# Kernel optimization log

Hardware: AMD Instinct MI355X
Metric: run time of the kernel (lower is better)

## Reference

```python
import jax, jax.numpy as jnp
from jax import lax
import numpy as np

D_MODEL = 1024
BATCH = 4
SEQ = 4096
DEPTH = 4

N_META = 16
BLOCK = 128
PAD = (-N_META) % BLOCK
EPS = 1e-6
NEG_INF = -1e30

MLA_HEADS = 4
MLA_NOPE = 64
MLA_ROPE = 32
MLA_V = 64
MLA_Q_RANK = 256
MLA_KV_RANK = 128
ROPE_THETA = 10000.0

RW_HEADS = 4
RW_HEAD = 64
RW_W = RW_HEADS * RW_HEAD
RW_DECAY_LORA = 64
RW_A_LORA = 64
RW_G_LORA = 128
RW_GN_EPS = 64e-5
RW_IN = 3 * RW_W + RW_DECAY_LORA + RW_A_LORA + RW_G_LORA
RW_SPLITS = [RW_W, 2 * RW_W, 3 * RW_W, 3 * RW_W + RW_DECAY_LORA, 3 * RW_W + RW_DECAY_LORA + RW_A_LORA]

SB_HEADS = 4
SB_HEAD = 64
SB_W = SB_HEADS * SB_HEAD

GLA_HEADS = 4
GLA_DK = 32
GLA_DV = 64
GLA_GATE_LORA = 16
GLA_TAU = 16.0
GLA_QK = GLA_HEADS * GLA_DK
GLA_W = GLA_HEADS * GLA_DV
GLA_IN = 2 * GLA_QK + GLA_W + GLA_GATE_LORA + GLA_W
GLA_SPLITS = [GLA_QK, 2 * GLA_QK, 2 * GLA_QK + GLA_W, 2 * GLA_QK + GLA_W + GLA_GATE_LORA]

N_BRANCH = 4
BRANCH_W = 256
IN_SIZES = [MLA_Q_RANK, MLA_KV_RANK, MLA_ROPE, RW_IN, 3 * SB_W, GLA_IN, N_BRANCH * D_MODEL]
IN_SPLITS = [int(s) for s in np.cumsum(IN_SIZES)[:-1]]
IN_TOTAL = int(sum(IN_SIZES))

D_FF = 2816
CONV_W = 3


def rmsnorm(x, g):
    xf = x.astype(jnp.float32)
    y = xf * lax.rsqrt(jnp.mean(xf * xf, axis=-1, keepdims=True) + EPS)
    return (y * g).astype(x.dtype)


def shift(t):
    return jnp.pad(t[:, :-1], ((0, 0), (1, 0), (0, 0)))


def pad_front(t):
    return jnp.pad(t, ((0, 0), (PAD, 0)) + ((0, 0),) * (t.ndim - 2))


def rope(x, pos):
    half = x.shape[-1] // 2
    freqs = ROPE_THETA ** (-jnp.arange(half, dtype=jnp.float32) / half)
    ang = pos.astype(jnp.float32)[:, None] * freqs[None, :]
    cos = jnp.cos(ang)[None, :, None, :]
    sin = jnp.sin(ang)[None, :, None, :]
    x1, x2 = x[..., :half], x[..., half:]
    return jnp.concatenate([x1 * cos - x2 * sin, x1 * sin + x2 * cos], axis=-1).astype(x.dtype)


def sweep_blocks(weights_fn, q, k, v):
    B, Lp, H, dk = q.shape
    nb = Lp // BLOCK
    scale = dk ** -0.5
    k_pos = jnp.arange(Lp)[None, :]
    qb = q.reshape(B, nb, BLOCK, H, dk).swapaxes(0, 1)

    def one(args):
        q_blk, i = args
        z = jnp.einsum('bqhd,bkhd->bhqk', q_blk, k).astype(jnp.float32) * scale
        q_pos = (i * BLOCK + jnp.arange(BLOCK))[:, None]
        w = weights_fn(z, q_pos, k_pos)
        return jnp.einsum('bhqk,bkhd->bqhd', w.astype(v.dtype), v)

    out = lax.map(one, (qb, jnp.arange(nb)))
    return out.swapaxes(0, 1).reshape(B, Lp, H, v.shape[-1])


def softmax_weights(z, q_pos, k_pos):
    mask = (k_pos <= q_pos) & (k_pos >= PAD)
    return jax.nn.softmax(jnp.where(mask, z, NEG_INF), axis=-1)


def stick_breaking_weights(z, q_pos, k_pos):
    mask = (k_pos < q_pos) & (k_pos >= PAD)
    log_keep = jnp.where(mask, jax.nn.log_sigmoid(-z), 0.0)
    log_later = lax.cumsum(log_keep, axis=3, reverse=True) - log_keep
    return jnp.where(mask, jnp.exp(jax.nn.log_sigmoid(z) + log_later), 0.0)


def gla_chunked(q, k, v, log_a):
    B, Lp, H, dk = q.shape
    dv = v.shape[-1]
    nc = Lp // BLOCK

    def chunks(t):
        return t.astype(jnp.float32).reshape(B, nc, BLOCK, H, t.shape[-1]).transpose(1, 0, 3, 2, 4)

    causal = jnp.tril(jnp.ones((BLOCK, BLOCK), dtype=bool))[:, :, None]

    def step(S, inp):
        qc, kc, vc, gc = inp
        b = jnp.cumsum(gc, axis=2)
        inter = jnp.einsum('bhik,bhkv->bhiv', qc * jnp.exp(b), S)
        rel = jnp.exp(jnp.where(causal, b[:, :, :, None, :] - b[:, :, None, :, :], NEG_INF))
        scores = jnp.einsum('bhik,bhisk->bhis', qc, rel * kc[:, :, None, :, :])
        intra = jnp.einsum('bhis,bhsv->bhiv', scores, vc)
        b_end = b[:, :, -1:, :]
        S = S * jnp.exp(b_end[:, :, 0, :, None]) + jnp.einsum('bhsk,bhsv->bhkv', kc * jnp.exp(b_end - b), vc)
        return S, inter + intra

    S0 = jnp.zeros((B, H, dk, dv), jnp.float32)
    _, o = lax.scan(step, S0, (chunks(q), chunks(k), chunks(v), chunks(log_a)))
    return o.transpose(1, 0, 3, 2, 4).reshape(B, Lp, H, dv).astype(v.dtype)


def mla_branch(cq, ckv, kr, pos, q_norm, w_uq, kv_norm, w_ukv):
    B, L, _ = cq.shape
    q = (rmsnorm(cq, q_norm) @ w_uq).reshape(B, L, MLA_HEADS, MLA_NOPE + MLA_ROPE)
    kv = (rmsnorm(ckv, kv_norm) @ w_ukv).reshape(B, L, MLA_HEADS, MLA_NOPE + MLA_V)
    k_rope = jnp.broadcast_to(rope(kr[:, :, None, :], pos), (B, L, MLA_HEADS, MLA_ROPE))
    q = jnp.concatenate([q[..., :MLA_NOPE], rope(q[..., MLA_NOPE:], pos)], axis=-1)
    k = jnp.concatenate([kv[..., :MLA_NOPE], k_rope], axis=-1)
    v = kv[..., MLA_NOPE:]
    o = sweep_blocks(softmax_weights, pad_front(q), pad_front(k), pad_front(v))[:, PAD:]
    return o.reshape(B, L, MLA_HEADS * MLA_V)


def rwkv7_branch(z_rw, mu, w0, w2, a0, a2, g2, k_k, k_a, r_k, ln_w, ln_b):
    B, L, _ = z_rw.shape
    z = z_rw + (shift(z_rw) - z_rw) * mu
    r, k, v, wl, al, gl = jnp.split(z, RW_SPLITS, axis=-1)
    w = -jax.nn.softplus(-(w0 + jnp.tanh(wl) @ w2)) - 0.5
    decay = jnp.exp(-jnp.exp(w.astype(jnp.float32)))
    a = jax.nn.sigmoid(a0 + al @ a2)
    g = jax.nn.sigmoid(gl) @ g2

    def heads(t):
        return t.astype(jnp.float32).reshape(B, L, RW_HEADS, RW_HEAD)

    kk = heads(k * k_k)
    kk = kk / jnp.maximum(jnp.linalg.norm(kk, axis=-1, keepdims=True), 1e-12)
    a = heads(a)
    k = heads(k) * (1.0 + (a - 1.0) * k_a.astype(jnp.float32).reshape(RW_HEADS, RW_HEAD))
    r, v, decay = heads(r), heads(v), heads(decay)

    def step(S, inp):
        r_t, w_t, k_t, v_t, kk_t, a_t = inp
        s_kk = jnp.einsum('bhvk,bhk->bhv', S, kk_t)
        S = S * w_t[:, :, None, :] - s_kk[..., None] * (kk_t * a_t)[:, :, None, :] + v_t[..., None] * k_t[:, :, None, :]
        return S, jnp.einsum('bhvk,bhk->bhv', S, r_t)

    tm = lambda t: t.swapaxes(0, 1)
    S0 = jnp.zeros((B, RW_HEADS, RW_HEAD, RW_HEAD), jnp.float32)
    _, y = lax.scan(step, S0, (tm(r), tm(decay), tm(k), tm(v), tm(kk), tm(a)))
    y = tm(y)
    mean = jnp.mean(y, axis=-1, keepdims=True)
    var = jnp.var(y, axis=-1, keepdims=True)
    y = (y - mean) * lax.rsqrt(var + RW_GN_EPS)
    y = y * ln_w.reshape(RW_HEADS, RW_HEAD) + ln_b.reshape(RW_HEADS, RW_HEAD)
    y = y + jnp.sum(r * k * r_k, axis=-1, keepdims=True) * v
    return (y.reshape(B, L, RW_W) * g).astype(z_rw.dtype)


def stick_breaking_branch(z_sb):
    B, L, _ = z_sb.shape
    q, k, v = [t.reshape(B, L, SB_HEADS, SB_HEAD) for t in jnp.split(z_sb, 3, axis=-1)]
    o = sweep_blocks(stick_breaking_weights, pad_front(q), pad_front(k), pad_front(v))[:, PAD:]
    return o.reshape(B, L, SB_W)


def gla_branch(z_gla, a2, a_b, norm_g):
    B, L, _ = z_gla.shape
    q, k, v, al, r = jnp.split(z_gla, GLA_SPLITS, axis=-1)
    q = q.reshape(B, L, GLA_HEADS, GLA_DK) * GLA_DK ** -0.5
    k = k.reshape(B, L, GLA_HEADS, GLA_DK)
    v = v.reshape(B, L, GLA_HEADS, GLA_DV)
    log_a = (jax.nn.log_sigmoid((al @ a2 + a_b).astype(jnp.float32)) / GLA_TAU).reshape(B, L, GLA_HEADS, GLA_DK)
    o = gla_chunked(pad_front(q), pad_front(k), pad_front(v), pad_front(log_a))[:, PAD:]
    o = rmsnorm(o, norm_g.reshape(GLA_HEADS, GLA_DV))
    return o.reshape(B, L, GLA_W) * jax.nn.silu(r)


def token_mixing(n, pos, w_in, mla_q_norm, mla_w_uq, mla_kv_norm, mla_w_ukv,
                 rw_mu, rw_w0, rw_w2, rw_a0, rw_a2, rw_g2, rw_k_k, rw_k_a, rw_r_k, rw_ln_w, rw_ln_b,
                 gla_a2, gla_a_b, gla_norm, gate_b, w_branch, w_out):
    B, L, _ = n.shape
    cq, ckv, kr, z_rw, z_sb, z_gla, gate_logits = jnp.split(n @ w_in, IN_SPLITS, axis=-1)
    y_mla = mla_branch(cq, ckv, kr, pos, mla_q_norm, mla_w_uq, mla_kv_norm, mla_w_ukv)
    y_rw = rwkv7_branch(z_rw, rw_mu, rw_w0, rw_w2, rw_a0, rw_a2, rw_g2, rw_k_k, rw_k_a, rw_r_k, rw_ln_w, rw_ln_b)
    y_sb = stick_breaking_branch(z_sb)
    y_gla = gla_branch(z_gla, gla_a2, gla_a_b, gla_norm)
    y = jnp.stack([y_mla, y_rw, y_sb, y_gla], axis=2)
    branch = jnp.einsum('blnc,ncd->blnd', y, w_branch)
    gates = jax.nn.sigmoid(gate_logits.reshape(B, L, N_BRANCH, D_MODEL) + gate_b)
    return jnp.sum(gates * branch, axis=2) @ w_out


def conv_ffn(n, w_ffn_in, conv_w, conv_b, w_ffn_out):
    L = n.shape[1]
    a, u = jnp.split(n @ w_ffn_in, 2, axis=-1)
    a_pad = jnp.pad(a, ((0, 0), (CONV_W - 1, 0), (0, 0)))
    a = conv_b + sum(a_pad[:, j:j + L] * conv_w[j] for j in range(CONV_W))
    return (jax.nn.silu(a) * u) @ w_ffn_out


def setup_inputs(seed: int = 0) -> dict:
    key = jax.random.key(seed)
    ks = iter(jax.random.split(key, 40))

    def nrm(shape, scale):
        return scale * jax.random.normal(next(ks), shape, jnp.float32)

    def gain(shape):
        return 1.0 + nrm(shape, 0.02)

    return {
        "x": nrm((BATCH, SEQ, D_MODEL), 1.0),
        "meta_tokens": nrm((N_META, D_MODEL), 1.0),
        "norm_mix": gain((DEPTH, D_MODEL)),
        "w_in": nrm((DEPTH, D_MODEL, IN_TOTAL), D_MODEL ** -0.5),
        "mla_q_norm": gain((DEPTH, MLA_Q_RANK)),
        "mla_w_uq": nrm((DEPTH, MLA_Q_RANK, MLA_HEADS * (MLA_NOPE + MLA_ROPE)), MLA_Q_RANK ** -0.5),
        "mla_kv_norm": gain((DEPTH, MLA_KV_RANK)),
        "mla_w_ukv": nrm((DEPTH, MLA_KV_RANK, MLA_HEADS * (MLA_NOPE + MLA_V)), MLA_KV_RANK ** -0.5),
        "rw_mu": jax.random.uniform(next(ks), (DEPTH, RW_IN), jnp.float32),
        "rw_w0": nrm((DEPTH, RW_W), 0.5),
        "rw_w2": nrm((DEPTH, RW_DECAY_LORA, RW_W), RW_DECAY_LORA ** -0.5),
        "rw_a0": nrm((DEPTH, RW_W), 0.1),
        "rw_a2": nrm((DEPTH, RW_A_LORA, RW_W), RW_A_LORA ** -0.5),
        "rw_g2": nrm((DEPTH, RW_G_LORA, RW_W), RW_G_LORA ** -0.5),
        "rw_k_k": 0.85 + nrm((DEPTH, RW_W), 0.02),
# ... rest of the reference not shown
```

## Files before the change

kernel.hip:

```cpp
#include <hip/hip_runtime.h>
#include <hip/hip_cooperative_groups.h>
#include <stdint.h>
#include <stdio.h>
namespace cg = cooperative_groups;

#define DI __device__ __forceinline__
typedef unsigned short bf16_t;
typedef short bf16x8 __attribute__((ext_vector_type(8)));
typedef short s16x4 __attribute__((ext_vector_type(4)));
typedef float f32x16 __attribute__((ext_vector_type(16)));

constexpr int D = 1024, NBATCH = 4, SEQ = 4096, LTOK = 4112, PADF = 112, LP = 4224, M = NBATCH * LP;
constexpr int ZLD = 3072;
constexpr int ZC_CQ = 0, ZC_CKV = 256, ZC_KR = 384, ZC_RW = 416, ZC_SB = 1440, ZC_GLA = 2208;
constexpr int INTOT = 7088, GATE0 = 2992, DFF = 2816, MH = M / 2;

constexpr size_t al256(size_t x) { return (x + 255) & ~(size_t)255; }
constexpr size_t OFF_CTR = 0;
constexpr size_t OFF_H = 1024;
constexpr size_t OFF_NB = OFF_H + (size_t)M * D * 4;
constexpr size_t OFF_Y = OFF_NB + (size_t)M * D * 2;
constexpr size_t OFF_W = OFF_Y + (size_t)M * D * 2;
constexpr size_t W_WIN = 0;
constexpr size_t W_UQ = W_WIN + (size_t)INTOT * 1024 * 2;
constexpr size_t W_UKV = W_UQ + (size_t)384 * 256 * 2;
constexpr size_t W_BR = W_UKV + (size_t)512 * 128 * 2;
constexpr size_t W_OUT = W_BR + (size_t)4 * 1024 * 256 * 2;
constexpr size_t W_FIN = W_OUT + (size_t)1024 * 1024 * 2;
constexpr size_t W_FOUT = W_FIN + (size_t)5632 * 1024 * 2;
constexpr size_t W_END = W_FOUT + (size_t)1024 * DFF * 2;
constexpr size_t OFF_S = al256(OFF_W + W_END);
constexpr size_t S_Z = 0;
constexpr size_t S_CQN = S_Z + (size_t)M * ZLD * 2;
constexpr size_t S_CKVN = S_CQN + (size_t)M * 256 * 2;
constexpr size_t S_QM = S_CKVN + (size_t)M * 128 * 2;
constexpr size_t S_KM = S_QM + (size_t)M * 384 * 2;
constexpr size_t S_VTM = S_KM + (size_t)M * 384 * 2;
constexpr size_t S_VTS = S_VTM + (size_t)16 * 64 * LP * 2;
constexpr size_t S_RWA = S_VTS + (size_t)16 * 64 * LP * 2;
constexpr size_t S_RWB = S_RWA + (size_t)M * 256 * 4;
constexpr size_t S_RWG = S_RWB + (size_t)M * 1280 * 2;
constexpr size_t S_RWBON = S_RWG + (size_t)M * 256 * 2;
constexpr size_t S_GLA = S_RWBON + (size_t)M * 4 * 4;
constexpr size_t S_RWRAW = S_GLA + (size_t)M * 128 * 4;
constexpr size_t S_GLRAW = S_RWRAW + (size_t)M * 256 * 4;
constexpr size_t S_END = S_GLRAW + (size_t)M * 256 * 4;
constexpr size_t S_GATES = 0;
constexpr size_t S_MERGED = S_GATES + (size_t)M * 4096 * 2;
static_assert(S_MERGED + (size_t)M * 1024 * 2 <= S_END, "merged must fit");
constexpr size_t S_AU = 0;
constexpr size_t S_ACT = S_AU + (size_t)MH * 5632 * 2;
constexpr size_t WS_NEED = OFF_S + S_END;

struct Params { const float* in[31]; float* out; char* ws; };
#ifndef PHMASK
#define PHMASK 0xffffffffu
#endif
#define PH(b) if constexpr ((PHMASK >> (b)) & 1u)
constexpr int NTHR = 512, DYN_LDS = 131072;

DI int otid() { int t = threadIdx.x; asm volatile("" : "+v"(t)); return t; }
DI int obid() { int t = blockIdx.x; asm volatile("" : "+s"(t)); return t; }
DI float bf2f(bf16_t v) { return __uint_as_float(((unsigned)v) << 16); }
DI bf16_t f2bf(float f) { unsigned u = __float_as_uint(f); u += 0x7fffu + ((u >> 16) & 1u); return (bf16_t)(u >> 16); }
DI unsigned pack2(float a, float b) { return (unsigned)f2bf(a) | ((unsigned)f2bf(b) << 16); }
DI float wsum(float x) { x += __shfl_xor(x, 32); x += __shfl_xor(x, 16); x += __shfl_xor(x, 8); x += __shfl_xor(x, 4); x += __shfl_xor(x, 2); x += __shfl_xor(x, 1); return x; }
template <int CTRL> DI float dppf(float x) { return __int_as_float(__builtin_amdgcn_update_dpp(0, __float_as_int(x), CTRL, 0xf, 0xf, true)); }
DI float red16(float x) { x += dppf<0xB1>(x); x += dppf<0x4E>(x); x += dppf<0x141>(x); x += dppf<0x140>(x); return x; }
DI float sigmoidf_(float x) { return 1.0f / (1.0f + __expf(-x)); }
DI float softplusf_(float x) { return fmaxf(x, 0.f) + __logf(1.0f + __expf(-fabsf(x))); }
DI float tanhf_(float x) { return 1.0f - 2.0f / (1.0f + __expf(2.0f * x)); }
DI void rope_sc(int tok, int i, float& s, float& c) {
    float fr = exp2f(-(float)i * (13.287712379549449f / 16.0f));
    float ang = (float)tok * fr;
    double rv = (double)ang * 0.15915494309189535;
    rv -= floor(rv);
    float f = (float)rv;
    s = __builtin_amdgcn_sinf(f); c = __builtin_amdgcn_cosf(f);
}
#define MFMA(a, b, c) __builtin_amdgcn_mfma_f32_32x32x16_bf16((a), (b), (c), 0, 0, 0)

namespace pg8 {
// ... 238 lines not shown
    static constexpr bool PERM = true, AFTER_DRAIN = false;
    bf16_t* O; int ldc; const float* bias;
    __device__ __forceinline__ void operator()(const f32x4 (&acc)[2][2][4][2], const Unit& u, int wr, int wc, int fr, int fq) const {
        const int row0 = u.pm * BM + wr * 64 + fr, col0 = u.pn * BM + wc * 32 + 8 * fq;
        f32x4 bv[2][2];
#pragma unroll
        for (int bj = 0; bj < 2; ++bj)
#pragma unroll
            for (int n = 0; n < 2; ++n) bv[bj][n] = *(const f32x4*)(bias + col0 + bj * HALF + 4 * n);
#pragma unroll
        for (int ai = 0; ai < 2; ++ai)
#pragma unroll
            for (int m = 0; m < 4; ++m) { bf16_t* rowp = O + (size_t)(row0 + ai * HALF + m * 16) * ldc + col0;
#pragma unroll
                for (int bj = 0; bj < 2; ++bj) { f32x4 v0 = acc[ai][bj][m][0] + bv[bj][0], v1 = acc[ai][bj][m][1] + bv[bj][1];
#pragma unroll
                    for (int e = 0; e < 4; ++e) { v0[e] = 1.0f / (1.0f + __expf(-v0[e])); v1[e] = 1.0f / (1.0f + __expf(-v1[e])); }
                    u32x4 w; w.x = cvt_pk_bf16(v0[0], v0[1]); w.y = cvt_pk_bf16(v0[2], v0[3]); w.z = cvt_pk_bf16(v1[0], v1[1]); w.w = cvt_pk_bf16(v1[2], v1[3]);
                    *(u32x4*)(rowp + bj * HALF) = w; } }
    }
};
struct EpiResid {
    static constexpr bool PERM = true, AFTER_DRAIN = false;
    float* h; int row_off;
    __device__ __forceinline__ void operator()(const f32x4 (&acc)[2][2][4][2], const Unit& u, int wr, int wc, int fr, int fq) const {
        const int row0 = row_off + u.pm * BM + wr * 64 + fr, col0 = u.pn * BM + wc * 32 + 8 * fq;
#pragma unroll
        for (int ai = 0; ai < 2; ++ai)
#pragma unroll
            for (int m = 0; m < 4; ++m) { const int R = row0 + ai * HALF + m * 16;
                if (R % LP >= PADF) { float* rowp = h + (size_t)R * 1024 + col0;
#pragma unroll
                    for (int bj = 0; bj < 2; ++bj) { f32x4* p0 = (f32x4*)(rowp + bj * HALF); f32x4* p1 = p0 + 1;
                        const f32x4 o0 = *p0, o1 = *p1; *p0 = o0 + acc[ai][bj][m][0]; *p1 = o1 + acc[ai][bj][m][1]; } } }
    }
};
}
DI void convT(const float* __restrict__ W, int K, int N, bf16_t* __restrict__ Wt, int gtid, int gthreads) {
    const int K8 = K >> 3; const long total = (long)N * K8;
    for (long u = gtid; u < total; u += gthreads) {
        const int n = (int)(u % N), k8 = (int)(u / N);
        const float* src = W + (size_t)(k8 * 8) * N + n;
        float v[8];
#pragma unroll
        for (int j = 0; j < 8; ++j) v[j] = src[(size_t)j * N];
        uint4 o; o.x = pack2(v[0], v[1]); o.y = pack2(v[2], v[3]); o.z = pack2(v[4], v[5]); o.w = pack2(v[6], v[7]);
        *(uint4*)(Wt + (size_t)n * K + k8 * 8) = o;
    }
}

DI void phase_norm(int mode, const Params& p, float* h, const float* __restrict__ g, bf16_t* nb) {
    const int lane = otid() & 63, wv = otid() >> 6;
    for (int R = obid() * 8 + wv; R < M; R += gridDim.x * 8) {
        const int b = R / LP, pos = R % LP;
        const float* src = h + (size_t)R * D; bool zero = false;
        if (mode == 1) { if (pos < PADF) zero = true; else if (pos < 128) src = p.in[1] + (size_t)(pos - PADF) * D; else src = p.in[0] + ((size_t)b * SEQ + pos - 128) * D; }
        if (mode == 2 && pos < 128) continue;
        float4 v[4]; float ss = 0.f;
#pragma unroll
        for (int i = 0; i < 4; ++i) {
// ... 245 lines not shown
        for (int mt = 0; mt < 2; ++mt)
#pragma unroll
            for (int s2 = 0; s2 < 2; ++s2) O[mt] = MFMA(vf[mt][s2], pb[s2], O[mt]);
    }
    float inv = 1.0f;
    if (!SB) { const float lt = lrun + __shfl_xor(lrun, 32); inv = 1.0f / lt; }
    bf16_t* yrow = y + (size_t)(b * LP + qpos) * 1024 + ycol0 + h * 64;
#pragma unroll
    for (int mt = 0; mt < 2; ++mt)
#pragma unroll
        for (int g = 0; g < 4; ++g) {
            uint2 w; w.x = pack2(O[mt][4 * g] * inv, O[mt][4 * g + 1] * inv); w.y = pack2(O[mt][4 * g + 2] * inv, O[mt][4 * g + 3] * inv);
            *(uint2*)(yrow + mt * 32 + 8 * g + 4 * hh) = w;
        }
}

DI void rwkv_item(int item, char* S, float* lds) {
    const float* rwA = (const float*)(S + S_RWA); const bf16_t* rwB = (const bf16_t*)(S + S_RWB); float* raw = (float*)(S + S_RWRAW);
    const int bh = item >> 1, rg = item & 1, b = bh >> 2, h = bh & 3;
    const int tid = otid(), lane = tid & 63, wave = tid >> 6, part = lane & 15, rowl = wave * 4 + (lane >> 4);
    float* vecb = lds;
    float* vb = lds + 2 * 5120;
    const size_t Rb = (size_t)b * LP + PADF;
    float4 st[3]; float sv;
    auto gload = [&](int c) {
#pragma unroll
        for (int i = 0; i < 3; ++i) {
            const int idx = tid + 512 * i, step = idx / 80, rem = idx % 80, vec = rem >> 4, c4 = rem & 15;
            const size_t R = Rb + c * 16 + step;
            if (idx >= 1280) {}
            else if (vec == 1) st[i] = *(const float4*)(rwA + R * 256 + h * 64 + c4 * 4);
            else {
                const int plane = vec == 0 ? 3 : (vec == 2 ? 4 : (vec == 3 ? 1 : 0));
                const uint2 raw2 = *(const uint2*)(rwB + R * 1280 + plane * 256 + h * 64 + c4 * 4);
                st[i] = make_float4(__uint_as_float(raw2.x << 16), __uint_as_float(raw2.x & 0xffff0000u), __uint_as_float(raw2.y << 16), __uint_as_float(raw2.y & 0xffff0000u));
            }
        }
        { const int step = tid >> 5, row = tid & 31; sv = bf2f(rwB[(Rb + c * 16 + step) * 1280 + 512 + h * 64 + rg * 32 + row]); }
    };
    auto lstore = [&](int buf) {
#pragma unroll
        for (int i = 0; i < 3; ++i) {
            const int idx = tid + 512 * i, step = idx / 80, rem = idx % 80, vec = rem >> 4, c4 = rem & 15;
            if (idx < 1280) *(float4*)(vecb + buf * 5120 + step * 320 + vec * 64 + c4 * 4) = st[i];
        }
        vb[buf * 512 + tid] = sv;
    };
    gload(0); lstore(0); __syncthreads();
    float4 Sx = make_float4(0.f, 0.f, 0.f, 0.f);
    constexpr int NC = LTOK / 16;
    for (int c = 0; c < NC; ++c) {
        const int cur = c & 1;
        if (c + 1 < NC) gload(c + 1);
        const float* vbp = vecb + cur * 5120 + part * 4;
#pragma unroll 4
        for (int s = 0; s < 16; ++s) {
            const float4 kk = *(const float4*)(vbp + s * 320), w = *(const float4*)(vbp + s * 320 + 64), kka = *(const float4*)(vbp + s * 320 + 128);
            const float4 k = *(const float4*)(vbp + s * 320 + 192), rr = *(const float4*)(vbp + s * 320 + 256);
            const float vv = vb[cur * 512 + s * 32 + rowl];
            float sa = (Sx.x * kk.x + Sx.y * kk.y) + (Sx.z * kk.z + Sx.w * kk.w);
            sa = red16(sa);
            Sx.x = Sx.x * w.x + (vv * k.x - sa * kka.x);
            Sx.y = Sx.y * w.y + (vv * k.y - sa * kka.y);
            Sx.z = Sx.z * w.z + (vv * k.z - sa * kka.z);
            Sx.w = Sx.w * w.w + (vv * k.w - sa * kka.w);
            float yy = (Sx.x * rr.x + Sx.y * rr.y) + (Sx.z * rr.z + Sx.w * rr.w);
            yy = red16(yy);
            if (part == 0) raw[(Rb + c * 16 + s) * 256 + h * 64 + rg * 32 + rowl] = yy;
        }
        if (c + 1 < NC) lstore(cur ^ 1);
        __syncthreads();
    }
}

DI void gla_item(int item, char* S, float* lds) {
    const float* glA = (const float*)(S + S_GLA); const bf16_t* Z = (const bf16_t*)(S + S_Z); float* raw = (float*)(S + S_GLRAW);
    const int bh = item >> 1, rg = item & 1, b = bh >> 2, h = bh & 3;
    const int tid = otid(), lane = tid & 63, wave = tid >> 6, part = lane & 15, rowl = wave * 4 + (lane >> 4);
    float* vecb = lds;
    float* vb = lds + 2 * 1536;
    const size_t Rb = (size_t)b * LP + PADF;
    float4 st[1]; float sv;
    auto gload = [&](int c) {
#pragma unroll
        for (int i = 0; i < 1; ++i) {
            const int idx = tid;
            if (idx < 384) {
                const int step = idx / 24, rem = idx % 24, vec = rem >> 3, c4 = rem & 7;
                const size_t R = Rb + c * 16 + step;
                if (vec == 0) st[i] = *(const float4*)(glA + R * 128 + h * 32 + c4 * 4);
                else {
                    const uint2 raw2 = *(const uint2*)(Z + R * ZLD + ZC_GLA + (vec == 1 ? 128 : 0) + h * 32 + c4 * 4);
                    st[i] = make_float4(__uint_as_float(raw2.x << 16), __uint_as_float(raw2.x & 0xffff0000u), __uint_as_float(raw2.y << 16), __uint_as_float(raw2.y & 0xffff0000u));
                }
            }
        }
        { const int step = tid >> 5, row = tid & 31; sv = bf2f(Z[(Rb + c * 16 + step) * ZLD + ZC_GLA + 256 + h * 64 + rg * 32 + row]); }
    };
    auto lstore = [&](int buf) {
#pragma unroll
        for (int i = 0; i < 1; ++i) {
            const int idx = tid;
            if (idx < 384) { const int step = idx / 24, rem = idx % 24, vec = rem >> 3, c4 = rem & 7; *(float4*)(vecb + buf * 1536 + step * 96 + vec * 32 + c4 * 4) = st[i]; }
        }
        vb[buf * 512 + tid] = sv;
    };
    gload(0); lstore(0); __syncthreads();
    float s0 = 0.f, s1 = 0.f;
    constexpr int NC = LTOK / 16;
    for (int c = 0; c < NC; ++c) {
        const int cur = c & 1;
        if (c + 1 < NC) gload(c + 1);
        const float* vbp = vecb + cur * 1536 + part * 2;
#pragma unroll 4
        for (int s = 0; s < 16; ++s) {
            const float2 a = *(const float2*)(vbp + s * 96), k = *(const float2*)(vbp + s * 96 + 32), q = *(const float2*)(vbp + s * 96 + 64);
            const float vv = vb[cur * 512 + s * 32 + rowl];
            s0 = a.x * s0 + k.x * vv; s1 = a.y * s1 + k.y * vv;
            float o = red16(q.x * s0 + q.y * s1);
            if (part == 0) raw[(Rb + c * 16 + s) * 256 + h * 64 + rg * 32 + rowl] = o;
        }
        if (c + 1 < NC) lstore(cur ^ 1);
        __syncthreads();
    }
}


__global__ void __launch_bounds__(NTHR, 2) mega(Params p) {
    cg::grid_group grid = cg::this_grid();
    extern __shared__ __attribute__((aligned(16))) unsigned char dynlds[];
    __shared__ int s_item;
    PG8_LAS unsigned char* ldsL = (PG8_LAS unsigned char*)dynlds;
    float* ldsf = (float*)dynlds;
    char* ws = p.ws;
    unsigned* ctr = (unsigned*)(ws + OFF_CTR);
    float* h = (float*)(ws + OFF_H); bf16_t* nb = (bf16_t*)(ws + OFF_NB); bf16_t* y = (bf16_t*)(ws + OFF_Y);
    char* Wb = ws + OFF_W; char* S = ws + OFF_S;
    bf16_t* winT = (bf16_t*)(Wb + W_WIN); bf16_t* uqT = (bf16_t*)(Wb + W_UQ); bf16_t* ukvT = (bf16_t*)(Wb + W_UKV); bf16_t* brT = (bf16_t*)(Wb + W_BR);
    bf16_t* woutT = (bf16_t*)(Wb + W_OUT); bf16_t* finT = (bf16_t*)(Wb + W_FIN); bf16_t* foutT = (bf16_t*)(Wb + W_FOUT);
    bf16_t* Z = (bf16_t*)(S + S_Z); bf16_t* cqn = (bf16_t*)(S + S_CQN); bf16_t* ckvn = (bf16_t*)(S + S_CKVN); bf16_t* Qm = (bf16_t*)(S + S_QM); bf16_t* Km = (bf16_t*)(S + S_KM);
    bf16_t* VTm = (bf16_t*)(S + S_VTM); bf16_t* VTs = (bf16_t*)(S + S_VTS); bf16_t* merged = (bf16_t*)(S + S_MERGED); bf16_t* gates = (bf16_t*)(S + S_GATES);
    bf16_t* au = (bf16_t*)(S + S_AU); bf16_t* act = (bf16_t*)(S + S_ACT);
    const int gthreads = gridDim.x * NTHR, G = gridDim.x;

    for (int layer = 0; layer < 4; ++layer) {
        LayerW L;
        L.q_norm = p.in[4] + layer * 256; L.kv_norm = p.in[6] + layer * 128; L.mu = p.in[8] + layer * 1024; L.w0 = p.in[9] + layer * 256;
        L.w2 = p.in[10] + layer * 64 * 256; L.a0 = p.in[11] + layer * 256; L.a2 = p.in[12] + layer * 64 * 256; L.g2 = p.in[13] + layer * 128 * 256;
        L.k_k = p.in[14] + layer * 256; L.k_a = p.in[15] + layer * 256; L.r_k = p.in[16] + layer * 256; L.ln_w = p.in[17] + layer * 256; L.ln_b = p.in[18] + layer * 256;
        L.gla_a2 = p.in[19] + layer * 16 * 128; L.gla_a_b = p.in[20] + layer * 128; L.gla_norm = p.in[21] + layer * 256; L.gate_b = p.in[22] + layer * 4096;
        L.conv_w = p.in[27] + layer * 3 * DFF; L.conv_b = p.in[28] + layer * DFF;

        PH(0) { const int gtid = obid() * NTHR + otid();
            convT(p.in[3] + (size_t)layer * 1024 * INTOT, 1024, INTOT, winT, gtid, gthreads);
            convT(p.in[5] + (size_t)layer * 256 * 384, 256, 384, uqT, gtid, gthreads);
            convT(p.in[7] + (size_t)layer * 128 * 512, 128, 512, ukvT, gtid, gthreads);
            for (int n = 0; n < 4; ++n) convT(p.in[23] + ((size_t)layer * 4 + n) * 256 * 1024, 256, 1024, brT + (size_t)n * 1024 * 256, gtid, gthreads);
            convT(p.in[24] + (size_t)layer * 1024 * 1024, 1024, 1024, woutT, gtid, gthreads);
            convT(p.in[26] + (size_t)layer * 1024 * 5632, 1024, 5632, finT, gtid, gthreads);
            convT(p.in[29] + (size_t)layer * DFF * 1024, DFF, 1024, foutT, gtid, gthreads);
            phase_norm(layer == 0 ? 1 : 0, p, h, p.in[2] + layer * 1024, nb);
        }
        grid.sync();

        PH(1) { pg8::Gemm g{nb, winT, M, ZLD, 1024}; pg8::StaticOrder So; So.init(M, ZLD, G, obid()); pg8::EpiStoreBf16 E{Z, ZLD};
            pg8::gemm_phase<pg8::EpiStoreBf16, pg8::StaticOrder, true, true>(ldsL, g, So, E); }
        grid.sync();

        PH(2) phase_prep(L, S, ldsf);
        grid.sync();

        PH(3) phase_gemm_small<2>(cqn, 256, uqT, 256, M, 384, 256, dynlds,
                      [&](int row, int col, float v) { Qm[(size_t)row * 384 + col] = f2bf(v); });
        PH(4) phase_gemm_small<2>(ckvn, 128, ukvT, 128, M, 512, 128, dynlds,
                      [&](int row, int col, float v) {
                          const int hd = col >> 7, c = col & 127;
                          if (c < 64) Km[(size_t)row * 384 + hd * 96 + c] = f2bf(v);
                          else { const int b = row / LP, pos = row % LP; VTm[((size_t)((b * 4 + hd) * 64 + (c - 64))) * LP + pos] = f2bf(v); }
                      });
        grid.sync();

        for (;;) {
            const int tid = otid();
            if (tid == 0) s_item = (int)atomicAdd(ctr + layer, 1u);
            __syncthreads();
            const int item = s_item;
            __syncthreads();
            if (item >= 64 + 17 * 32) break;
            if (item < 32) { PH(5) rwkv_item(item, S, ldsf); }
            else if (item < 64) { PH(6) gla_item(item - 32, S, ldsf); }
            else {
                const int a = item - 64, qblk = 16 - a / 32, rem = a % 32, bh = rem & 15;
                if (rem < 16) { PH(7) attn_item<false>(bh, qblk, Qm, Km, 384, VTm, y, 0); }
                else { PH(8) attn_item<true>(bh, qblk, Z + ZC_SB, Z + ZC_SB + 256, ZLD, VTs, y, 512); }
            }
        }
        grid.sync();

        PH(9) {
            const float* rwRaw = (const float*)(S + S_RWRAW); const float* glRaw = (const float*)(S + S_GLRAW);
            const bf16_t* rwB = (const bf16_t*)(S + S_RWB); const bf16_t* rwG = (const bf16_t*)(S + S_RWG); const float* rwBon = (const float*)(S + S_RWBON);
            const int tid0 = otid(), half = tid0 >> 8, tid = tid0 & 255;
            const float lnw = L.ln_w[tid], lnb = L.ln_b[tid], gn = L.gla_norm[tid];
            for (int R = obid() * 2 + half; R < M; R += 2 * G) {
                if (R % LP < PADF) continue;
                {
                    const float yv = rwRaw[(size_t)R * 256 + tid];
                    const float mean = wsum(yv) * (1.0f / 64.0f), d = yv - mean;
                    const float var = wsum(d * d) * (1.0f / 64.0f);
                    float yn = d * rsqrtf(var + 64e-5f) * lnw + lnb;
                    yn += rwBon[(size_t)R * 4 + (tid >> 6)] * bf2f(rwB[(size_t)R * 1280 + 512 + tid]);
                    y[(size_t)R * 1024 + 256 + tid] = f2bf(yn * bf2f(rwG[(size_t)R * 256 + tid]));
                }
                {
                    const float o = glRaw[(size_t)R * 256 + tid] * 0.17677669529663687f;
                    const float ms = wsum(o * o) * (1.0f / 64.0f);
                    const float on = o * rsqrtf(ms + 1e-6f) * gn;
                    const float rgv = bf2f(Z[(size_t)R * ZLD + ZC_GLA + 528 + tid]);
                    y[(size_t)R * 1024 + 768 + tid] = f2bf(on * rgv * sigmoidf_(rgv));
                }
            }
        }
        grid.sync();

        PH(10) { pg8::Gemm g{nb, winT + (size_t)GATE0 * 1024, M, 4096, 1024}; pg8::StaticOrder So; So.init(M, 4096, G, obid()); pg8::EpiGate E{gates, 4096, L.gate_b};
            pg8::gemm_phase<pg8::EpiGate, pg8::StaticOrder, true, true>(ldsL, g, So, E); }
        grid.sync();

        PH(11) {
            const int tid0 = otid(), half = tid0 >> 8, vt = tid0 & 255, bid = obid();
            bf16_t* lds = (bf16_t*)(dynlds + half * 40960);
            constexpr int nT = (M / 128) * 16;
            const int iters = (nT + 2 * G - 1) / (2 * G);
            for (int it = 0; it < iters; ++it) {
                int t = (it * G + bid) * 2 + half; const bool active = t < nT; if (!active) t = nT - 1;
                const int mt = t >> 4, nt = t & 15, m0 = mt * 128, n0 = nt * 64;
                f32x16 out[2][1]; acc_zero<1>(out);
                const int lane = vt & 63, wave = vt >> 6, wm = wave >> 1, wn = wave & 1, r = lane & 31, hh = lane >> 5;
                for (int n = 0; n < 4; ++n) {
                    f32x16 ab[2][1]; acc_zero<1>(ab);
                    gemm_tile<1>(ab, y + (size_t)m0 * 1024 + n * 256, 1024, brT + (size_t)(n * 1024 + n0) * 256, 256, 256, lds, vt);
                    const bf16_t* gp = gates + (size_t)(m0 + wm * 64 + 4 * hh) * 4096 + n * 1024 + n0 + wn * 32 + r;
#pragma unroll
                    for (int a = 0; a < 2; ++a)
#pragma unroll
                        for (int i = 0; i < 16; ++i) out[a][0][i] += bf2f(gp[(size_t)(a * 32 + (i & 3) + 8 * (i >> 2)) * 4096]) * ab[a][0][i];
                }
                if (active) epi_foreach<1>(out, m0, n0, vt, [&](int row, int col, float v) { merged[(size_t)row * 1024 + col] = f2bf(v); });
            }
        }
        grid.sync();

        PH(12) { pg8::Gemm g{merged, woutT, M, 1024, 1024}; pg8::StaticOrder So; So.init(M, 1024, G, obid()); pg8::EpiResid E{h, 0};
            pg8::gemm_phase<pg8::EpiResid, pg8::StaticOrder, true, true>(ldsL, g, So, E); }
        grid.sync();

        PH(13) phase_norm(0, p, h, p.in[25] + layer * 1024, nb);
        grid.sync();

        for (int hf = 0; hf < 2; ++hf) {
            PH(14) { pg8::Gemm g{nb + (size_t)hf * MH * 1024, finT, MH, 5632, 1024}; pg8::StaticOrder So; So.init(MH, 5632, G, obid()); pg8::EpiStoreBf16 E{au, 5632};
                pg8::gemm_phase<pg8::EpiStoreBf16, pg8::StaticOrder, true, true>(ldsL, g, So, E); }
            grid.sync();
            PH(15) {
                const long total = (long)MH * (DFF / 4); const int gtid = obid() * NTHR + otid();
                for (long u = gtid; u < total; u += gthreads) {
                    const int rl = (int)(u / (DFF / 4)), f = (int)(u % (DFF / 4)) * 4;
                    const int tok = (hf * MH + rl) % LP - PADF;
                    const bf16_t* a2p = au + (size_t)rl * 5632 + f;
                    float out4[4];
                    const float4 cb = *(const float4*)(L.conv_b + f), w0 = *(const float4*)(L.conv_w + f), w1 = *(const float4*)(L.conv_w + DFF + f), w2 = *(const float4*)(L.conv_w + 2 * DFF + f);
                    const float cbv[4] = {cb.x, cb.y, cb.z, cb.w}, w0v[4] = {w0.x, w0.y, w0.z, w0.w}, w1v[4] = {w1.x, w1.y, w1.z, w1.w}, w2v[4] = {w2.x, w2.y, w2.z, w2.w};
                    const uint2 c0 = *(const uint2*)a2p, uu = *(const uint2*)(a2p + DFF);
                    uint2 c1 = make_uint2(0u, 0u), c2 = make_uint2(0u, 0u);
                    if (tok >= 1) c1 = *(const uint2*)(a2p - 5632);
                    if (tok >= 2) c2 = *(const uint2*)(a2p - 2 * 5632);
                    const float a0v[4] = {__uint_as_float(c0.x << 16), __uint_as_float(c0.x & 0xffff0000u), __uint_as_float(c0.y << 16), __uint_as_float(c0.y & 0xffff0000u)};
                    const float a1v[4] = {__uint_as_float(c1.x << 16), __uint_as_float(c1.x & 0xffff0000u), __uint_as_float(c1.y << 16), __uint_as_float(c1.y & 0xffff0000u)};
                    const float a2v[4] = {__uint_as_float(c2.x << 16), __uint_as_float(c2.x & 0xffff0000u), __uint_as_float(c2.y << 16), __uint_as_float(c2.y & 0xffff0000u)};
                    const float uv[4] = {__uint_as_float(uu.x << 16), __uint_as_float(uu.x & 0xffff0000u), __uint_as_float(uu.y << 16), __uint_as_float(uu.y & 0xffff0000u)};
#pragma unroll
                    for (int e = 0; e < 4; ++e) { const float a = cbv[e] + w0v[e] * a2v[e] + w1v[e] * a1v[e] + w2v[e] * a0v[e]; out4[e] = a * sigmoidf_(a) * uv[e]; }
                    uint2 w; w.x = pack2(out4[0], out4[1]); w.y = pack2(out4[2], out4[3]);
                    *(uint2*)(act + (size_t)rl * DFF + f) = w;
                }
            }
            grid.sync();
            PH(16) { pg8::Gemm g{act, foutT, MH, 1024, DFF}; pg8::StaticOrder So; So.init(MH, 1024, G, obid()); pg8::EpiResid E{h, hf * MH};
                pg8::gemm_phase<pg8::EpiResid, pg8::StaticOrder, true, true>(ldsL, g, So, E); }
            grid.sync();
        }
    }
    PH(17) phase_norm(2, p, h, p.in[30], nb);
}

extern "C" void kernel_launch(void* const* d_in, const int* in_sizes, int n_in, void* d_out, int out_size, void* d_ws, size_t ws_size, hipStream_t stream) {
    static int grid_blocks = 0;
    if (!grid_blocks) {
        int dev = 0, cus = 0, per_cu = 0;
        (void)hipGetDevice(&dev);
        (void)hipDeviceGetAttribute(&cus, hipDeviceAttributeMultiprocessorCount, dev);
        if (hipFuncSetAttribute((const void*)mega, hipFuncAttributeMaxDynamicSharedMemorySize, DYN_LDS) != hipSuccess) fprintf(stderr, "hipFuncSetAttribute failed\n");
        (void)hipOccupancyMaxActiveBlocksPerMultiprocessor(&per_cu, mega, NTHR, DYN_LDS);
        if (per_cu != 1) fprintf(stderr, "note: occupancy query says %d blocks per CU; launching one per CU\n", per_cu);
        (void)hipGetLastError();
        grid_blocks = cus;
    }
    if (ws_size < WS_NEED) fprintf(stderr, "workspace too small: %zu < %zu\n", ws_size, (size_t)WS_NEED);
    Params p{};
    for (int i = 0; i < 31; ++i) p.in[i] = (const float*)d_in[i];
    p.out = (float*)d_out; p.ws = (char*)d_ws;
    (void)hipMemsetAsync(d_ws, 0, 1024, stream);
    void* args[] = {&p};
    hipError_t e = hipLaunchCooperativeKernel((void*)mega, dim3(grid_blocks), dim3(NTHR), args, DYN_LDS, stream);
    if (e != hipSuccess) fprintf(stderr, "cooperative launch failed: %s (grid %d)\n", hipGetErrorString(e), grid_blocks);
}
```

Baseline: 11.80 ms.

## Replace grid.sync with hierarchical XCD barrier and deepen RWKV/GLA scan prefetch

Swaps the cooperative-groups grid.sync between phases for a custom two-level barrier. Blocks first synchronize per XCD, then one representative per XCD synchronizes at the top level, with spin-sleep and a timeout fallback. The RWKV and GLA recurrent scans now prefetch two chunks ahead with separate register sets. Each lane keeps the output whose step matches its lane index, so the 16 stores per chunk become one store per lane. It also adds REP/REPMASK profiling scaffolding that is off by default, and a scale factor in the residual epilogue. The risks are the correctness of the hand-rolled barrier's memory ordering and extra register pressure from double-buffered staging.

```diff
diff --git a/kernel.hip b/kernel.hip
--- a/kernel.hip
+++ b/kernel.hip
@@ -17,7 +17,8 @@
 
 constexpr size_t al256(size_t x) { return (x + 255) & ~(size_t)255; }
 constexpr size_t OFF_CTR = 0;
-constexpr size_t OFF_H = 1024;
+constexpr size_t OFF_BAR = 1024;
+constexpr size_t OFF_H = 16384;
 constexpr size_t OFF_NB = OFF_H + (size_t)M * D * 4;
 constexpr size_t OFF_Y = OFF_NB + (size_t)M * D * 2;
 constexpr size_t OFF_W = OFF_Y + (size_t)M * D * 2;
@@ -58,6 +59,18 @@
 #endif
 #define PH(b) if constexpr ((PHMASK >> (b)) & 1u)
 constexpr int NTHR = 512, DYN_LDS = 131072;
+#ifndef REP2SEL
+#define REP2SEL 15
+#endif
+#ifndef REPMASK
+#define REPMASK 0u
+#endif
+#ifdef SYNC2
+#define GSYNC() do { xcd_barrier(xbar); xcd_barrier(xbar); } while (0)
+#else
+#define GSYNC() do { if (first_sync) { grid.sync(); first_sync = false; } else xcd_barrier(xbar); } while (0)
+#endif
+#define REP(b) for (int rep_ = 0; rep_ < (((REPMASK >> (b)) & 1u) ? 2 : 1); ++rep_)
 
 DI int otid() { int t = threadIdx.x; asm volatile("" : "+v"(t)); return t; }
 DI int obid() { int t = blockIdx.x; asm volatile("" : "+s"(t)); return t; }
@@ -342,7 +355,7 @@
 };
 struct EpiResid {
     static constexpr bool PERM = true, AFTER_DRAIN = false;
-    float* h; int row_off;
+    float* h; int row_off; float scale;
     __device__ __forceinline__ void operator()(const f32x4 (&acc)[2][2][4][2], const Unit& u, int wr, int wc, int fr, int fq) const {
         const int row0 = row_off + u.pm * BM + wr * 64 + fr, col0 = u.pn * BM + wc * 32 + 8 * fq;
 #pragma unroll
@@ -352,10 +365,78 @@
                 if (R % LP >= PADF) { float* rowp = h + (size_t)R * 1024 + col0;
 #pragma unroll
                     for (int bj = 0; bj < 2; ++bj) { f32x4* p0 = (f32x4*)(rowp + bj * HALF); f32x4* p1 = p0 + 1;
-                        const f32x4 o0 = *p0, o1 = *p1; *p0 = o0 + acc[ai][bj][m][0]; *p1 = o1 + acc[ai][bj][m][1]; } } }
+                        const f32x4 o0 = *p0, o1 = *p1; *p0 = o0 + acc[ai][bj][m][0] * scale; *p1 = o1 + acc[ai][bj][m][1] * scale; } } }
     }
 };
 }
+#define XB_TMO      128
+#define XB_XCNT(j)  (256  + 64 * (j))
+#define XB_XSUB(j)  (1280 + 64 * (j))
+#define XB_XGEN(j)  (2304 + 64 * (j))
+#define XB_TOP      3328
+#define XB_TOPGEN   3392
+#define XCD_BAR_WORDS 3456
+#define XB_SPIN_CAP (1u << 18)
+
+__device__ __forceinline__ unsigned xb_ld(unsigned* p)              { return __hip_atomic_load(p, __ATOMIC_RELAXED, __HIP_MEMORY_SCOPE_AGENT); }
+__device__ __forceinline__ unsigned xb_add(unsigned* p, unsigned v) { return __hip_atomic_fetch_add(p, v, __ATOMIC_RELAXED, __HIP_MEMORY_SCOPE_AGENT); }
+__device__ __forceinline__ unsigned xb_xcc_id() { return (unsigned)__builtin_amdgcn_s_getreg((3 << 11) | 20) & 0xFu; }
+#define XB_SPIN(cond, bar) do { unsigned _sp = 0; while (cond) { __builtin_amdgcn_s_sleep(1); \
+    if ((++_sp & 255u) == 0u) { if (xb_ld(&(bar)[XB_TMO])) break; if (_sp > XB_SPIN_CAP) { atomicAdd(&(bar)[XB_TMO], 1u); break; } } } } while (0)
+
+struct XcdBarrier {
+    unsigned* bar; unsigned x;
+    volatile PG8_LAS unsigned* st;
+};
+
+__device__ __forceinline__ XcdBarrier xcd_barrier_post(unsigned* bar, volatile PG8_LAS unsigned* st) {
+    XcdBarrier b; b.bar = bar; b.x = xb_xcc_id(); b.st = st;
+    if (threadIdx.x == 0) (void)xb_add(&bar[XB_XCNT(b.x)], 1u);
+    return b;
+}
+__device__ __forceinline__ void xcd_barrier_complete(unsigned* bar, unsigned x, unsigned& nloc, unsigned& nx) {
+    const unsigned G = gridDim.x * gridDim.y * gridDim.z;
+    unsigned sum, cnt, mine, sp = 0u;
+    for (;;) {
+        sum = 0u; cnt = 0u; mine = 0u;
+#pragma unroll
+        for (unsigned j = 0; j < 16; ++j) { const unsigned c = xb_ld(&bar[XB_XCNT(j)]); sum += c; cnt += (c > 0u) ? 1u : 0u; mine = (j == x) ? c : mine; }
+        if (sum == G) break;
+        __builtin_amdgcn_s_sleep(1);
+        if ((++sp & 255u) == 0u) { if (xb_ld(&bar[XB_TMO])) break; if (sp > XB_SPIN_CAP) { atomicAdd(&bar[XB_TMO], 1u); break; } }
+    }
+    nloc = mine > 0u ? mine : 1u; nx = cnt > 0u ? cnt : 1u;
+}
+
+__device__ __forceinline__ void xcd_barrier(const XcdBarrier& b) {
+    asm volatile("s_waitcnt vmcnt(0)" ::: "memory");
+    __syncthreads();
+    if (threadIdx.x == 0) {
+        unsigned* bar = b.bar;
+        __builtin_amdgcn_s_waitcnt(0);
+        unsigned nloc = b.st[0], nx = b.st[1];
+        if (nloc == 0u) { xcd_barrier_complete(bar, b.x, nloc, nx); b.st[0] = nloc; b.st[1] = nx; }
+        const unsigned old = xb_add(&bar[XB_XSUB(b.x)], 1u);
+        const unsigned gen = old / nloc;
+        if (old + 1u == (gen + 1u) * nloc) {
+            __builtin_amdgcn_fence(__ATOMIC_RELEASE, "agent");
+            asm volatile("s_waitcnt vmcnt(0)" ::: "memory");
+            const unsigned og = xb_add(&bar[XB_TOP], 1u);
+            const unsigned tg = og / nx;
+            if (og + 1u == (tg + 1u) * nx) xb_add(&bar[XB_TOPGEN], 1u);
+            else XB_SPIN(xb_ld(&bar[XB_TOPGEN]) == tg, bar);
+            __builtin_amdgcn_fence(__ATOMIC_ACQUIRE, "agent");
+            xb_add(&bar[XB_XGEN(b.x)], 1u);
+            asm volatile("s_waitcnt vmcnt(0)" ::: "memory");
+        } else {
+            XB_SPIN(xb_ld(&bar[XB_XGEN(b.x)]) == gen, bar);
+            __builtin_amdgcn_fence(__ATOMIC_ACQUIRE, "agent");
+            asm volatile("s_waitcnt vmcnt(0)" ::: "memory");
+        }
+    }
+    __syncthreads();
+}
+
 DI void convT(const float* __restrict__ W, int K, int N, bf16_t* __restrict__ Wt, int gtid, int gthreads) {
     const int K8 = K >> 3; const long total = (long)N * K8;
     for (long u = gtid; u < total; u += gthreads) {
@@ -647,8 +728,7 @@
     float* vecb = lds;
     float* vb = lds + 2 * 5120;
     const size_t Rb = (size_t)b * LP + PADF;
-    float4 st[3]; float sv;
-    auto gload = [&](int c) {
+    auto gload = [&](int c, float4 (&st)[3], float& sv) {
 #pragma unroll
         for (int i = 0; i < 3; ++i) {
             const int idx = tid + 512 * i, step = idx / 80, rem = idx % 80, vec = rem >> 4, c4 = rem & 15;
@@ -663,7 +743,7 @@
         }
         { const int step = tid >> 5, row = tid & 31; sv = bf2f(rwB[(Rb + c * 16 + step) * 1280 + 512 + h * 64 + rg * 32 + row]); }
     };
-    auto lstore = [&](int buf) {
+    auto lstore = [&](int buf, const float4 (&st)[3], float sv) {
 #pragma unroll
         for (int i = 0; i < 3; ++i) {
             const int idx = tid + 512 * i, step = idx / 80, rem = idx % 80, vec = rem >> 4, c4 = rem & 15;
@@ -671,18 +751,25 @@
         }
         vb[buf * 512 + tid] = sv;
     };
-    gload(0); lstore(0); __syncthreads();
+    float4 stA[3], stB[3]; float svA = 0.f, svB = 0.f;
+#pragma unroll
+    for (int i = 0; i < 3; ++i) { stA[i] = make_float4(0.f, 0.f, 0.f, 0.f); stB[i] = stA[i]; }
+    gload(0, stA, svA); lstore(0, stA, svA);
+    gload(1, stA, svA);
+    __syncthreads();
     float4 Sx = make_float4(0.f, 0.f, 0.f, 0.f);
     constexpr int NC = LTOK / 16;
     for (int c = 0; c < NC; ++c) {
         const int cur = c & 1;
-        if (c + 1 < NC) gload(c + 1);
+        if (c + 2 < NC) gload(c + 2, stB, svB);
         const float* vbp = vecb + cur * 5120 + part * 4;
-#pragma unroll 4
+        const float* vvp = vb + cur * 512 + rowl;
+        float ykeep = 0.f;
+#pragma unroll
         for (int s = 0; s < 16; ++s) {
             const float4 kk = *(const float4*)(vbp + s * 320), w = *(const float4*)(vbp + s * 320 + 64), kka = *(const float4*)(vbp + s * 320 + 128);
             const float4 k = *(const float4*)(vbp + s * 320 + 192), rr = *(const float4*)(vbp + s * 320 + 256);
-            const float vv = vb[cur * 512 + s * 32 + rowl];
+            const float vv = vvp[s * 32];
             float sa = (Sx.x * kk.x + Sx.y * kk.y) + (Sx.z * kk.z + Sx.w * kk.w);
             sa = red16(sa);
             Sx.x = Sx.x * w.x + (vv * k.x - sa * kka.x);
@@ -691,10 +778,14 @@
             Sx.w = Sx.w * w.w + (vv * k.w - sa * kka.w);
             float yy = (Sx.x * rr.x + Sx.y * rr.y) + (Sx.z * rr.z + Sx.w * rr.w);
             yy = red16(yy);
-            if (part == 0) raw[(Rb + c * 16 + s) * 256 + h * 64 + rg * 32 + rowl] = yy;
-        }
-        if (c + 1 < NC) lstore(cur ^ 1);
+            ykeep = (part == s) ? yy : ykeep;
+        }
+        raw[(Rb + c * 16 + part) * 256 + h * 64 + rg * 32 + rowl] = ykeep;
+        if (c + 1 < NC) lstore(cur ^ 1, stA, svA);
         __syncthreads();
+#pragma unroll
+        for (int i = 0; i < 3; ++i) stA[i] = stB[i];
+        svA = svB;
     }
 }
 
@@ -705,56 +796,53 @@
     float* vecb = lds;
     float* vb = lds + 2 * 1536;
     const size_t Rb = (size_t)b * LP + PADF;
-    float4 st[1]; float sv;
-    auto gload = [&](int c) {
-#pragma unroll
-        for (int i = 0; i < 1; ++i) {
-            const int idx = tid;
-            if (idx < 384) {
-                const int step = idx / 24, rem = idx % 24, vec = rem >> 3, c4 = rem & 7;
-                const size_t R = Rb + c * 16 + step;
-                if (vec == 0) st[i] = *(const float4*)(glA + R * 128 + h * 32 + c4 * 4);
-                else {
-                    const uint2 raw2 = *(const uint2*)(Z + R * ZLD + ZC_GLA + (vec == 1 ? 128 : 0) + h * 32 + c4 * 4);
-                    st[i] = make_float4(__uint_as_float(raw2.x << 16), __uint_as_float(raw2.x & 0xffff0000u), __uint_as_float(raw2.y << 16), __uint_as_float(raw2.y & 0xffff0000u));
-                }
+    auto gload = [&](int c, float4& st, float& sv) {
+        if (tid < 384) {
+            const int step = tid / 24, rem = tid % 24, vec = rem >> 3, c4 = rem & 7;
+            const size_t R = Rb + c * 16 + step;
+            if (vec == 0) st = *(const float4*)(glA + R * 128 + h * 32 + c4 * 4);
+            else {
+                const uint2 raw2 = *(const uint2*)(Z + R * ZLD + ZC_GLA + (vec == 1 ? 128 : 0) + h * 32 + c4 * 4);
+                st = make_float4(__uint_as_float(raw2.x << 16), __uint_as_float(raw2.x & 0xffff0000u), __uint_as_float(raw2.y << 16), __uint_as_float(raw2.y & 0xffff0000u));
             }
         }
         { const int step = tid >> 5, row = tid & 31; sv = bf2f(Z[(Rb + c * 16 + step) * ZLD + ZC_GLA + 256 + h * 64 + rg * 32 + row]); }
     };
-    auto lstore = [&](int buf) {
-#pragma unroll
-        for (int i = 0; i < 1; ++i) {
-            const int idx = tid;
-            if (idx < 384) { const int step = idx / 24, rem = idx % 24, vec = rem >> 3, c4 = rem & 7; *(float4*)(vecb + buf * 1536 + step * 96 + vec * 32 + c4 * 4) = st[i]; }
-        }
+    auto lstore = [&](int buf, const float4& st, float sv) {
+        if (tid < 384) { const int step = tid / 24, rem = tid % 24, vec = rem >> 3, c4 = rem & 7; *(float4*)(vecb + buf * 1536 + step * 96 + vec * 32 + c4 * 4) = st; }
         vb[buf * 512 + tid] = sv;
     };
-    gload(0); lstore(0); __syncthreads();
+    float4 stA = make_float4(0.f, 0.f, 0.f, 0.f), stB = stA; float svA = 0.f, svB = 0.f;
+    gload(0, stA, svA); lstore(0, stA, svA);
+    gload(1, stA, svA);
+    __syncthreads();
     float s0 = 0.f, s1 = 0.f;
     constexpr int NC = LTOK / 16;
     for (int c = 0; c < NC; ++c) {
         const int cur = c & 1;
-        if (c + 1 < NC) gload(c + 1);
+        if (c + 2 < NC) gload(c + 2, stB, svB);
         const float* vbp = vecb + cur * 1536 + part * 2;
-#pragma unroll 4
+        const float* vvp = vb + cur * 512 + rowl;
+        float okeep = 0.f;
+#pragma unroll
         for (int s = 0; s < 16; ++s) {
             const float2 a = *(const float2*)(vbp + s * 96), k = *(const float2*)(vbp + s * 96 + 32), q = *(const float2*)(vbp + s * 96 + 64);
-            const float vv = vb[cur * 512 + s * 32 + rowl];
+            const float vv = vvp[s * 32];
             s0 = a.x * s0 + k.x * vv; s1 = a.y * s1 + k.y * vv;
-            float o = red16(q.x * s0 + q.y * s1);
-            if (part == 0) raw[(Rb + c * 16 + s) * 256 + h * 64 + rg * 32 + rowl] = o;
-        }
-        if (c + 1 < NC) lstore(cur ^ 1);
+            const float o = red16(q.x * s0 + q.y * s1);
+            okeep = (part == s) ? o : okeep;
+        }
+        raw[(Rb + c * 16 + part) * 256 + h * 64 + rg * 32 + rowl] = okeep;
+        if (c + 1 < NC) lstore(cur ^ 1, stA, svA);
         __syncthreads();
-    }
-}
-
+        stA = stB; svA = svB;
+    }
+}
 
 __global__ void __launch_bounds__(NTHR, 2) mega(Params p) {
     cg::grid_group grid = cg::this_grid();
     extern __shared__ __attribute__((aligned(16))) unsigned char dynlds[];
-    __shared__ int s_item;
+    __shared__ __attribute__((aligned(16))) unsigned s_misc[4];
     PG8_LAS unsigned char* ldsL = (PG8_LAS unsigned char*)dynlds;
     float* ldsf = (float*)dynlds;
     char* ws = p.ws;
@@ -767,6 +855,10 @@
     bf16_t* VTm = (bf16_t*)(S + S_VTM); bf16_t* VTs = (bf16_t*)(S + S_VTS); bf16_t* merged = (bf16_t*)(S + S_MERGED); bf16_t* gates = (bf16_t*)(S + S_GATES);
     bf16_t* au = (bf16_t*)(S + S_AU); bf16_t* act = (bf16_t*)(S + S_ACT);
     const int gthreads = gridDim.x * NTHR, G = gridDim.x;
+    if (threadIdx.x < 4) s_misc[threadIdx.x] = 0u;
+    __syncthreads();
+    XcdBarrier xbar = xcd_barrier_post((unsigned*)(ws + OFF_BAR), (volatile PG8_LAS unsigned*)s_misc);
+    bool first_sync = true;
 
     for (int layer = 0; layer < 4; ++layer) {
         LayerW L;
@@ -776,7 +868,7 @@
         L.gla_a2 = p.in[19] + layer * 16 * 128; L.gla_a_b = p.in[20] + layer * 128; L.gla_norm = p.in[21] + layer * 256; L.gate_b = p.in[22] + layer * 4096;
         L.conv_w = p.in[27] + layer * 3 * DFF; L.conv_b = p.in[28] + layer * DFF;
 
-        PH(0) { const int gtid = obid() * NTHR + otid();
+        REP(0) PH(0) { const int gtid = obid() * NTHR + otid();
             convT(p.in[3] + (size_t)layer * 1024 * INTOT, 1024, INTOT, winT, gtid, gthreads);
             convT(p.in[5] + (size_t)layer * 256 * 384, 256, 384, uqT, gtid, gthreads);
             convT(p.in[7] + (size_t)layer * 128 * 512, 128, 512, ukvT, gtid, gthreads);
@@ -786,43 +878,43 @@
             convT(p.in[29] + (size_t)layer * DFF * 1024, DFF, 1024, foutT, gtid, gthreads);
             phase_norm(layer == 0 ? 1 : 0, p, h, p.in[2] + layer * 1024, nb);
         }
-        grid.sync();
-
-        PH(1) { pg8::Gemm g{nb, winT, M, ZLD, 1024}; pg8::StaticOrder So; So.init(M, ZLD, G, obid()); pg8::EpiStoreBf16 E{Z, ZLD};
+        GSYNC();
+
+        REP(1) PH(1) { pg8::Gemm g{nb, winT, M, ZLD, 1024}; pg8::StaticOrder So; So.init(M, ZLD, G, obid()); pg8::EpiStoreBf16 E{Z, ZLD};
             pg8::gemm_phase<pg8::EpiStoreBf16, pg8::StaticOrder, true, true>(ldsL, g, So, E); }
-        grid.sync();
-
-        PH(2) phase_prep(L, S, ldsf);
-        grid.sync();
-
-        PH(3) phase_gemm_small<2>(cqn, 256, uqT, 256, M, 384, 256, dynlds,
+        GSYNC();
+
+        REP(2) PH(2) phase_prep(L, S, ldsf);
+        GSYNC();
+
+        REP(3) PH(3) phase_gemm_small<2>(cqn, 256, uqT, 256, M, 384, 256, dynlds,
                       [&](int row, int col, float v) { Qm[(size_t)row * 384 + col] = f2bf(v); });
-        PH(4) phase_gemm_small<2>(ckvn, 128, ukvT, 128, M, 512, 128, dynlds,
+        REP(3) PH(4) phase_gemm_small<2>(ckvn, 128, ukvT, 128, M, 512, 128, dynlds,
                       [&](int row, int col, float v) {
                           const int hd = col >> 7, c = col & 127;
                           if (c < 64) Km[(size_t)row * 384 + hd * 96 + c] = f2bf(v);
                           else { const int b = row / LP, pos = row % LP; VTm[((size_t)((b * 4 + hd) * 64 + (c - 64))) * LP + pos] = f2bf(v); }
                       });
-        grid.sync();
-
-        for (;;) {
+        GSYNC();
+
+        REP(4) for (;;) {
             const int tid = otid();
-            if (tid == 0) s_item = (int)atomicAdd(ctr + layer, 1u);
+            if (tid == 0) s_misc[2] = atomicAdd(ctr + layer * 2 + rep_, 1u);
             __syncthreads();
-            const int item = s_item;
+            const int item = (int)s_misc[2];
             __syncthreads();
             if (item >= 64 + 17 * 32) break;
-            if (item < 32) { PH(5) rwkv_item(item, S, ldsf); }
-            else if (item < 64) { PH(6) gla_item(item - 32, S, ldsf); }
+            if (item < 32) { PH(5) if (rep_ == 0 || (REP2SEL & 1)) rwkv_item(item, S, ldsf); }
+            else if (item < 64) { PH(6) if (rep_ == 0 || (REP2SEL & 2)) gla_item(item - 32, S, ldsf); }
             else {
                 const int a = item - 64, qblk = 16 - a / 32, rem = a % 32, bh = rem & 15;
-                if (rem < 16) { PH(7) attn_item<false>(bh, qblk, Qm, Km, 384, VTm, y, 0); }
-                else { PH(8) attn_item<true>(bh, qblk, Z + ZC_SB, Z + ZC_SB + 256, ZLD, VTs, y, 512); }
-            }
-        }
-        grid.sync();
-
-        PH(9) {
+                if (rem < 16) { PH(7) if (rep_ == 0 || (REP2SEL & 4)) attn_item<false>(bh, qblk, Qm, Km, 384, VTm, y, 0); }
+                else { PH(8) if (rep_ == 0 || (REP2SEL & 8)) attn_item<true>(bh, qblk, Z + ZC_SB, Z + ZC_SB + 256, ZLD, VTs, y, 512); }
+            }
+        }
+        GSYNC();
+
+        REP(5) PH(9) {
             const float* rwRaw = (const float*)(S + S_RWRAW); const float* glRaw = (const float*)(S + S_GLRAW);
             const bf16_t* rwB = (const bf16_t*)(S + S_RWB); const bf16_t* rwG = (const bf16_t*)(S + S_RWG); const float* rwBon = (const float*)(S + S_RWBON);
             const int tid0 = otid(), half = tid0 >> 8, tid = tid0 & 255;
@@ -846,13 +938,13 @@
                 }
             }
         }
-        grid.sync();
-
-        PH(10) { pg8::Gemm g{nb, winT + (size_t)GATE0 * 1024, M, 4096, 1024}; pg8::StaticOrder So; So.init(M, 4096, G, obid()); pg8::EpiGate E{gates, 4096, L.gate_b};
+        GSYNC();
+
+        REP(6) PH(10) { pg8::Gemm g{nb, winT + (size_t)GATE0 * 1024, M, 4096, 1024}; pg8::StaticOrder So; So.init(M, 4096, G, obid()); pg8::EpiGate E{gates, 4096, L.gate_b};
             pg8::gemm_phase<pg8::EpiGate, pg8::StaticOrder, true, true>(ldsL, g, So, E); }
-        grid.sync();
-
-        PH(11) {
+        GSYNC();
+
+        REP(7) PH(11) {
             const int tid0 = otid(), half = tid0 >> 8, vt = tid0 & 255, bid = obid();
             bf16_t* lds = (bf16_t*)(dynlds + half * 40960);
             constexpr int nT = (M / 128) * 16;
@@ -874,20 +966,20 @@
                 if (active) epi_foreach<1>(out, m0, n0, vt, [&](int row, int col, float v) { merged[(size_t)row * 1024 + col] = f2bf(v); });
             }
         }
-        grid.sync();
-
-        PH(12) { pg8::Gemm g{merged, woutT, M, 1024, 1024}; pg8::StaticOrder So; So.init(M, 1024, G, obid()); pg8::EpiResid E{h, 0};
+        GSYNC();
+
+        REP(11) PH(12) { pg8::Gemm g{merged, woutT, M, 1024, 1024}; pg8::StaticOrder So; So.init(M, 1024, G, obid()); pg8::EpiResid E{h, 0, (((REPMASK >> 11) & 1u) && rep_ == 0) ? 0.f : 1.f};
             pg8::gemm_phase<pg8::EpiResid, pg8::StaticOrder, true, true>(ldsL, g, So, E); }
-        grid.sync();
-
-        PH(13) phase_norm(0, p, h, p.in[25] + layer * 1024, nb);
-        grid.sync();
+        GSYNC();
+
+        REP(8) PH(13) phase_norm(0, p, h, p.in[25] + layer * 1024, nb);
+        GSYNC();
 
         for (int hf = 0; hf < 2; ++hf) {
-            PH(14) { pg8::Gemm g{nb + (size_t)hf * MH * 1024, finT, MH, 5632, 1024}; pg8::StaticOrder So; So.init(MH, 5632, G, obid()); pg8::EpiStoreBf16 E{au, 5632};
+            REP(9) PH(14) { pg8::Gemm g{nb + (size_t)hf * MH * 1024, finT, MH, 5632, 1024}; pg8::StaticOrder So; So.init(MH, 5632, G, obid()); pg8::EpiStoreBf16 E{au, 5632};
                 pg8::gemm_phase<pg8::EpiStoreBf16, pg8::StaticOrder, true, true>(ldsL, g, So, E); }
-            grid.sync();
-            PH(15) {
+            GSYNC();
+            REP(10) PH(15) {
                 const long total = (long)MH * (DFF / 4); const int gtid = obid() * NTHR + otid();
                 for (long u = gtid; u < total; u += gthreads) {
                     const int rl = (int)(u / (DFF / 4)), f = (int)(u % (DFF / 4)) * 4;
@@ -910,10 +1002,10 @@
                     *(uint2*)(act + (size_t)rl * DFF + f) = w;
                 }
             }
-            grid.sync();
-            PH(16) { pg8::Gemm g{act, foutT, MH, 1024, DFF}; pg8::StaticOrder So; So.init(MH, 1024, G, obid()); pg8::EpiResid E{h, hf * MH};
+            GSYNC();
+            REP(12) PH(16) { pg8::Gemm g{act, foutT, MH, 1024, DFF}; pg8::StaticOrder So; So.init(MH, 1024, G, obid()); pg8::EpiResid E{h, hf * MH, (((REPMASK >> 12) & 1u) && rep_ == 0) ? 0.f : 1.f};
                 pg8::gemm_phase<pg8::EpiResid, pg8::StaticOrder, true, true>(ldsL, g, So, E); }
-            grid.sync();
+            GSYNC();
         }
     }
     PH(17) phase_norm(2, p, h, p.in[30], nb);
@@ -935,7 +1027,7 @@
     Params p{};
     for (int i = 0; i < 31; ++i) p.in[i] = (const float*)d_in[i];
     p.out = (float*)d_out; p.ws = (char*)d_ws;
-    (void)hipMemsetAsync(d_ws, 0, 1024, stream);
+    (void)hipMemsetAsync(d_ws, 0, 16384, stream);
     void* args[] = {&p};
     hipError_t e = hipLaunchCooperativeKernel((void*)mega, dim3(grid_blocks), dim3(NTHR), args, DYN_LDS, stream);
     if (e != hipSuccess) fprintf(stderr, "cooperative launch failed: %s (grid %d)\n", hipGetErrorString(e), grid_blocks);
```

After: 10.10 ms. -14.4%, faster.
